# Optimization experiments

Measured on AMD Instinct MI355X. Metric: run time of the kernel, lower is better.

## Reference

```python
"""One inference step of a hybrid streaming encoder layer stack (DEPTH layers).

Each layer (sandwich RMSNorm around every sub-layer, Conformer macaron order):
  h = x + 0.5 * post1(SwiGLU_1(pre1(x)))
  u = pre2(h)
  proj = u @ w_in  (one combined input projection, columns partitioned into
                    [MLA q-latent | MLA kv-latent | MLA rotary key | FoX q | FoX k | FoX v | FoX forget logits])
  head group A: multi-head latent attention (8 heads, low-rank q and kv, decoupled rotary key),
                block-causal over chunks of CHUNK frames
  head group B: forgetting attention (8 heads, no positional encoding, per-frame causal,
                logit[t,s] += sum_{s<j<=t} log f[j])
  h = h + post2(concat(A, B) @ w_out)
  y = h + 0.5 * post3(SwiGLU_2(pre3(h)))

Inputs:
  x_prompt        (BATCH, SEQ, D_MODEL)        first chunks of new streams, positions 0..SEQ-1
  x_sample        (DEC_BATCH, DEC_SEQ, D_MODEL) next frames of running streams, positions PAST_LEN..
  cache_mla_ckv   (DEPTH, DEC_BATCH, PAST_LEN, KV_LORA)       normalised compressed kv latent
  cache_mla_krope (DEPTH, DEC_BATCH, PAST_LEN, ROPE_DIM)      rotated decoupled rotary key
  cache_fox_k     (DEPTH, DEC_BATCH, PAST_LEN, FOX_HEADS, FOX_HEAD_DIM)
  cache_fox_v     (DEPTH, DEC_BATCH, PAST_LEN, FOX_HEADS, FOX_HEAD_DIM)
  cache_fox_logf  (DEPTH, DEC_BATCH, PAST_LEN, FOX_HEADS)     per-row log forget values
  followed by the weights (leading DEPTH axis).

Returns the tuple
  (y_prompt (BATCH, SEQ, D_MODEL), y_sample (DEC_BATCH, DEC_SEQ, D_MODEL),
   new_mla_ckv_prompt (DEPTH, BATCH, SEQ, KV_LORA), new_mla_krope_prompt (DEPTH, BATCH, SEQ, ROPE_DIM),
   new_fox_k_prompt (DEPTH, BATCH, SEQ, FOX_HEADS, FOX_HEAD_DIM), new_fox_v_prompt (same),
   new_fox_logf_prompt (DEPTH, BATCH, SEQ, FOX_HEADS),
   new_mla_ckv_sample (DEPTH, DEC_BATCH, DEC_SEQ, KV_LORA), new_mla_krope_sample (DEPTH, DEC_BATCH, DEC_SEQ, ROPE_DIM),
   new_fox_k_sample (DEPTH, DEC_BATCH, DEC_SEQ, FOX_HEADS, FOX_HEAD_DIM), new_fox_v_sample (same),
   new_fox_logf_sample (DEPTH, DEC_BATCH, DEC_SEQ, FOX_HEADS))
"""
import jax, jax.numpy as jnp
from jax import lax
import numpy as np

D_MODEL = 1024
BATCH = 8
SEQ = 8192
DEPTH = 1
DEC_BATCH = 8
DEC_SEQ = 16
PAST_LEN = 4096

CHUNK = 64
Q_BLOCK = 128
EPS = 1e-6
D_FF = 2816
MLA_HEADS = 8
Q_LORA = 384
KV_LORA = 256
NOPE_DIM = 64
ROPE_DIM = 32
MLA_V_DIM = 64
ROPE_THETA = 10000.0
FOX_HEADS = 8
FOX_HEAD_DIM = 64
FOX_W = FOX_HEADS * FOX_HEAD_DIM
MIX_W = MLA_HEADS * MLA_V_DIM + FOX_W
IN_COLS = Q_LORA + KV_LORA + ROPE_DIM + 3 * FOX_W + FOX_HEADS


def _rmsnorm(x, g):
    x32 = x.astype(jnp.float32)
    y = x32 * lax.rsqrt(jnp.mean(x32 * x32, axis=-1, keepdims=True) + EPS)
    return (y * g.astype(jnp.float32)).astype(x.dtype)


def _swiglu(x, w_gu, w_down):
    gate, up = jnp.split(x @ w_gu, 2, axis=-1)
    return (jax.nn.silu(gate) * up) @ w_down


def _rope(x, pos):
    half = x.shape[-1] // 2
    freqs = ROPE_THETA ** (-jnp.arange(half, dtype=jnp.float32) / half)
    ang = pos.astype(jnp.float32)[:, None] * freqs[None, :]
    cos = jnp.cos(ang)[None, :, None, :]
    sin = jnp.sin(ang)[None, :, None, :]
    x1 = x[..., :half].astype(jnp.float32)
    x2 = x[..., half:].astype(jnp.float32)
    out = jnp.concatenate([x1 * cos - x2 * sin, x1 * sin + x2 * cos], axis=-1)
    return out.astype(x.dtype)


def _attend(q, k, v, q_pos, k_pos, per_frame, lq=None, lk=None):
    """Softmax attention swept over query blocks.
    q (B,Tq,H,dk), k (B,Tk,H,dk), v (B,Tk,H,dv); q_pos (Tq,), k_pos (Tk,).
    per_frame: key s visible iff s <= t; else iff chunk(s) <= chunk(t).
    lq (B,Tq,H), lk (B,Tk,H): cumulative log-forget sums; logit += lq[t] - lk[s]."""
    B, Tq, H, dk = q.shape
    qb = Q_BLOCK if Tq % Q_BLOCK == 0 else Tq
    nb = Tq // qb
    scale = dk ** -0.5
    k_chunk = k_pos // CHUNK
    decay = lq is not None
    lk_t = jnp.swapaxes(lk, 1, 2)[:, :, None, :] if decay else None

    def block(xs):
        qi, pi = xs[0], xs[1]
        s = jnp.einsum('bqhd,bkhd->bhqk', qi, k, preferred_element_type=jnp.float32) * scale
        if per_frame:
            mask = k_pos[None, :] <= pi[:, None]
        else:
            mask = k_chunk[None, :] <= (pi // CHUNK)[:, None]
        if decay:
            li = jnp.swapaxes(xs[2], 1, 2)[..., None]
            s = s + (li - lk_t)
        s = jnp.where(mask[None, None], s, -jnp.inf)
        p = jax.nn.softmax(s, axis=-1)
        return jnp.einsum('bhqk,bkhd->bqhd', p.astype(v.dtype), v)

    xs = (jnp.swapaxes(q.reshape(B, nb, qb, H, dk), 0, 1), q_pos.reshape(nb, qb))
    if decay:
        xs = xs + (jnp.swapaxes(lq.reshape(B, nb, qb, H), 0, 1),)
    o = lax.map(block, xs)
    return jnp.swapaxes(o, 0, 1).reshape(B, Tq, H, v.shape[-1])


def _token_mix(u, q_pos, past, w_in, b_forget, g_q_latent, w_q_up, g_kv_latent, w_kv_up, w_out):
    B, T, _ = u.shape
    proj = u @ w_in
    sizes = (Q_LORA, KV_LORA, ROPE_DIM, FOX_W, FOX_W, FOX_W, FOX_HEADS)
    idx = np.cumsum(sizes)[:-1].tolist()
    c_q, c_kv, k_rope, f_q, f_k, f_v, f_gate = jnp.split(proj, idx, axis=-1)

    q = (_rmsnorm(c_q, g_q_latent) @ w_q_up).reshape(B, T, MLA_HEADS, NOPE_DIM + ROPE_DIM)
    q = jnp.concatenate([q[..., :NOPE_DIM], _rope(q[..., NOPE_DIM:], q_pos)], axis=-1)
    c_kv = _rmsnorm(c_kv, g_kv_latent)
    k_rope = _rope(k_rope[:, :, None, :], q_pos)[:, :, 0, :]

    f_q = f_q.reshape(B, T, FOX_HEADS, FOX_HEAD_DIM)
    f_k = f_k.reshape(B, T, FOX_HEADS, FOX_HEAD_DIM)
    f_v = f_v.reshape(B, T, FOX_HEADS, FOX_HEAD_DIM)
    logf = jax.nn.log_sigmoid(f_gate.astype(jnp.float32) + b_forget.astype(jnp.float32))

    new_rows = (c_kv, k_rope, f_k, f_v, logf)
    if past is None:
        ckv_all, krope_all, fk_all, fv_all, logf_all = new_rows
        k_pos = q_pos
    else:
        p_ckv, p_krope, p_fk, p_fv, p_logf = past
        ckv_all = jnp.concatenate([p_ckv, c_kv], axis=1)
        krope_all = jnp.concatenate([p_krope, k_rope], axis=1)
        fk_all = jnp.concatenate([p_fk, f_k], axis=1)
        fv_all = jnp.concatenate([p_fv, f_v], axis=1)
        logf_all = jnp.concatenate([p_logf.astype(jnp.float32), logf], axis=1)
        k_pos = jnp.arange(ckv_all.shape[1])
    Tk = ckv_all.shape[1]

    kv = (ckv_all @ w_kv_up).reshape(B, Tk, MLA_HEADS, NOPE_DIM + MLA_V_DIM)
    k_mla = jnp.concatenate(
        [kv[..., :NOPE_DIM], jnp.broadcast_to(krope_all[:, :, None, :], (B, Tk, MLA_HEADS, ROPE_DIM))], axis=-1)
    o_mla = _attend(q, k_mla, kv[..., NOPE_DIM:], q_pos, k_pos, per_frame=False)

    lk = jnp.cumsum(logf_all, axis=1)
    lq = lk[:, Tk - T:]
    o_fox = _attend(f_q, fk_all, fv_all, q_pos, k_pos, True, lq, lk)

    o = jnp.concatenate([o_mla.reshape(B, T, -1), o_fox.reshape(B, T, -1)], axis=-1) @ w_out
    return o, new_rows


def setup_inputs(seed: int = 0) -> dict:
    key = jax.random.key(seed)
    ks = jax.random.split(key, 32)
    f32 = jnp.float32

    def nrm(k, shape, scale=1.0):
        return jax.random.normal(k, shape, f32) * scale

    def gain(k, n):
        return 1.0 + 0.02 * jax.random.normal(k, (DEPTH, n), f32)

    return {
        "x_prompt": nrm(ks[0], (BATCH, SEQ, D_MODEL)),
        "x_sample": nrm(ks[1], (DEC_BATCH, DEC_SEQ, D_MODEL)),
        "cache_mla_ckv": nrm(ks[2], (DEPTH, DEC_BATCH, PAST_LEN, KV_LORA)),
        "cache_mla_krope": nrm(ks[3], (DEPTH, DEC_BATCH, PAST_LEN, ROPE_DIM)),
        "cache_fox_k": nrm(ks[4], (DEPTH, DEC_BATCH, PAST_LEN, FOX_HEADS, FOX_HEAD_DIM)),
        "cache_fox_v": nrm(ks[5], (DEPTH, DEC_BATCH, PAST_LEN, FOX_HEADS, FOX_HEAD_DIM)),
        "cache_fox_logf": jax.nn.log_sigmoid(3.0 + nrm(ks[6], (DEPTH, DEC_BATCH, PAST_LEN, FOX_HEADS))),
        "g_ffn1_pre": gain(ks[7], D_MODEL),
        "g_ffn1_post": gain(ks[8], D_MODEL),
        "w_ffn1_gu": nrm(ks[9], (DEPTH, D_MODEL, 2 * D_FF), D_MODEL ** -0.5),
        "w_ffn1_down": nrm(ks[10], (DEPTH, D_FF, D_MODEL), D_FF ** -0.5),
        "g_mix_pre": gain(ks[11], D_MODEL),
        "g_mix_post": gain(ks[12], D_MODEL),
        "w_in": nrm(ks[13], (DEPTH, D_MODEL, IN_COLS), D_MODEL ** -0.5),
        "b_forget": 3.0 + 0.1 * nrm(ks[14], (DEPTH, FOX_HEADS)),
        "g_q_latent": gain(ks[15], Q_LORA),
        "w_q_up": nrm(ks[16], (DEPTH, Q_LORA, MLA_HEADS * (NOPE_DIM + ROPE_DIM)), Q_LORA ** -0.5),
        "g_kv_latent": gain(ks[17], KV_LORA),
        "w_kv_up": nrm(ks[18], (DEPTH, KV_LORA, MLA_HEADS * (NOPE_DIM + MLA_V_DIM)), KV_LORA ** -0.5),
        "w_out": nrm(ks[19], (DEPTH, MIX_W, D_MODEL), MIX_W ** -0.5),
        "g_ffn2_pre": gain(ks[20], D_MODEL),
        "g_ffn2_post": gain(ks[21], D_MODEL),
        "w_ffn2_gu": nrm(ks[22], (DEPTH, D_MODEL, 2 * D_FF), D_MODEL ** -0.5),
        "w_ffn2_down": nrm(ks[23], (DEPTH, D_FF, D_MODEL), D_FF ** -0.5),
    }


def reference(x_prompt, x_sample, cache_mla_ckv, cache_mla_krope, cache_fox_k, cache_fox_v, cache_fox_logf,
              g_ffn1_pre, g_ffn1_post, w_ffn1_gu, w_ffn1_down, g_mix_pre, g_mix_post, w_in, b_forget,
              g_q_latent, w_q_up, g_kv_latent, w_kv_up, w_out, g_ffn2_pre, g_ffn2_post, w_ffn2_gu, w_ffn2_down):
    past_len = cache_mla_ckv.shape[2]
    pos_p = jnp.arange(x_prompt.shape[1])
    pos_s = past_len + jnp.arange(x_sample.shape[1])

    xp, xs = x_prompt, x_sample
    rows_p, rows_s = [], []
    for l in range(DEPTH):
        def layer(x, pos, past):
            h = x + 0.5 * _rmsnorm(
                _swiglu(_rmsnorm(x, g_ffn1_pre[l]), w_ffn1_gu[l], w_ffn1_down[l]), g_ffn1_post[l])
            mix, rows = _token_mix(_rmsnorm(h, g_mix_pre[l]), pos, past, w_in[l], b_forget[l],
                                   g_q_latent[l], w_q_up[l], g_kv_latent[l], w_kv_up[l], w_out[l])
            h = h + _rmsnorm(mix, g_mix_post[l])
            h = h + 0.5 * _rmsnorm(
                _swiglu(_rmsnorm(h, g_ffn2_pre[l]), w_ffn2_gu[l], w_ffn2_down[l]), g_ffn2_post[l])
            return h, rows

        xp, rp = layer(xp, pos_p, None)
        xs, rs = layer(xs, pos_s, (cache_mla_ckv[l], cache_mla_krope[l], cache_fox_k[l],
                                   cache_fox_v[l], cache_fox_logf[l]))
        rows_p.append(rp)
        rows_s.append(rs)

    p_ckv, p_krope, p_fk, p_fv, p_logf = [jnp.stack([r[i] for r in rows_p]) for i in range(5)]
    s_ckv, s_krope, s_fk, s_fv, s_logf = [jnp.stack([r[i] for r in rows_s]) for i in range(5)]
    return (xp, xs, p_ckv, p_krope, p_fk, p_fv, p_logf, s_ckv, s_krope, s_fk, s_fv, s_logf)
```

## Files before the change

### kernel.hip

```cpp
#include <hip/hip_runtime.h>
#include <hip/hip_cooperative_groups.h>
#include <cstdio>
#include <cstdint>
namespace cg = cooperative_groups;
namespace pg8 {
#define PG8_LAS __attribute__((address_space(3)))
typedef unsigned short bf16_t;
typedef short bf16x8 __attribute__((ext_vector_type(8)));
typedef float f32x4 __attribute__((ext_vector_type(4)));
typedef unsigned u32x4 __attribute__((ext_vector_type(4)));
constexpr int BM = 256, BK = 64, HALF = 128, HTB = HALF * BK * 2  , STAGE_BYTES = 8 * HTB, NXCD = 8, WGM = 8;

__host__ __device__ __forceinline__ int lds_byte(int r, int c) { const int st = (r >> 4) * 2 + (c >> 5), rr = r & 15, cc = c & 31, ob = rr * 64 + cc * 2; return st * 1024 + (ob ^ (((ob >> 9) & 1) << 5)); }
__host__ __device__ __forceinline__ void stage_rc(int b, int& R, int& C) { const int st = b / 1024, sb = b % 1024, swz = sb ^ (((sb >> 9) & 1) << 5); R = (st >> 1) * 16 + swz / 64; C = (st & 1) * 32 + (swz % 64) / 2; }
__host__ __device__ __forceinline__ int perm32(int rho) { const int n = rho >> 4, i = rho & 15; return 8 * (i >> 2) + 4 * n + (i & 3); }

struct Unit { int pm, pn; };
struct Gemm { const bf16_t* A; const bf16_t* Bt; int M, N, K; };

struct StaticOrder {
    int nM, nN, nwg, G, c;
    __host__ __device__ void init(int M, int N, int G_, int c_) { nM = M / BM; nN = N / BM; nwg = nM * nN; G = G_; c = c_; }
    __host__ __device__ bool next(int i, Unit& u) const {
        const long L = (long)i * G + c; if (L >= nwg) return false;
// ... 209 lines not shown
__device__ __forceinline__ unsigned f2bf(float f) { unsigned u = __builtin_bit_cast(unsigned, f); return (u + 0x7fffu + ((u >> 16) & 1u)) >> 16; }
__device__ __forceinline__ unsigned pk2(float lo, float hi) { return pg8::cvt_pk_bf16(lo, hi); }
__device__ __forceinline__ float bf2f(unsigned short b) { return __builtin_bit_cast(float, (unsigned)b << 16); }
__device__ __forceinline__ float bflo(unsigned w) { return __builtin_bit_cast(float, w << 16); }
__device__ __forceinline__ float bfhi(unsigned w) { return __builtin_bit_cast(float, w & 0xffff0000u); }
__device__ __forceinline__ float wave_sum(float v) {
#pragma unroll
    for (int o = 1; o < 64; o <<= 1) v += __shfl_xor(v, o);
    return v;
}
__device__ __forceinline__ int keyrow(int n) { return n < NP ? n : NP + ((n - NP) >> 4) * SKEYS + PAST + ((n - NP) & 15); }
__device__ __forceinline__ int rowpos(int n) { return n < NP ? (n & (SEQ - 1)) : PAST + ((n - NP) & 15); }

struct MapId  { __device__ __forceinline__ int col(int c) const { return c; } };
struct MapGU  { __device__ __forceinline__ int col(int c) const { return ((c >> 7) & 1) * DFF + (c >> 8) * 128 + (c & 127); } };
struct MapIn  { __device__ __forceinline__ int col(int c) const { return c < NIN ? c : -1; } };
struct MapQ   { __device__ __forceinline__ int col(int c) const { const int h = c / 96, w = c % 96; if (w < 64) return c; const int p = w - 64; return h * 96 + 64 + ((p & 1) ? (p >> 1) + 16 : (p >> 1)); } };
template <class Map> __device__ __forceinline__ void transpose_w(const float* W, int K, int Nsrc, bf16* WT, int Ndst, Map map, LAS float* scr, int gw, int NGW, int lane) {
    const int nblk = Ndst / 32, items = (K / 64) * nblk;
    for (int it = gw; it < items; it += NGW) {
        const int kb = it / nblk, nb = it % nblk, k0 = 64 * kb, n0 = 32 * nb;
        const int sc = map.col(n0 + (lane & 31));
#pragma unroll 8
        for (int i = 0; i < 32; ++i) { const int kk = 2 * i + (lane >> 5); scr[kk * 33 + (lane & 31)] = sc >= 0 ? W[(size_t)(k0 + kk) * Nsrc + sc] : 0.f; }
        asm volatile("s_waitcnt lgkmcnt(0)" ::: "memory");
        const int c = lane & 7;
#pragma unroll
        for (int j = 0; j < 4; ++j) { const int n = (lane >> 3) + 8 * j; const LAS float* s = scr + (8 * c) * 33 + n;
            u32x4 o; o.x = pk2(s[0 * 33], s[1 * 33]); o.y = pk2(s[2 * 33], s[3 * 33]); o.z = pk2(s[4 * 33], s[5 * 33]); o.w = pk2(s[6 * 33], s[7 * 33]);
            *(u32x4*)(WT + (size_t)(n0 + n) * K + k0 + 8 * c) = o; }
        asm volatile("s_waitcnt lgkmcnt(0)" ::: "memory");
    }
}
__device__ __forceinline__ void rope_cs(int pos, int i, float& c, float& s) {
    double f = 1.0; for (int k = 0; k < i; ++k) f *= 0.56234132519034908;
    const double ang = (double)pos * f;
    const double q = __builtin_rint(ang * 0.63661977236758134);
    const double y = (ang - q * 1.5707963267948966) - q * 6.123233995736766e-17;
    const double y2 = y * y;
    const double sn = y * (1.0 + y2 * (-1.0 / 6 + y2 * (1.0 / 120 + y2 * (-1.0 / 5040 + y2 * (1.0 / 362880 + y2 * (-1.0 / 39916800 + y2 * (1.0 / 6227020800.0)))))));
    const double cs = 1.0 + y2 * (-0.5 + y2 * (1.0 / 24 + y2 * (-1.0 / 720 + y2 * (1.0 / 40320 + y2 * (-1.0 / 3628800 + y2 * (1.0 / 479001600 + y2 * (-1.0 / 87178291200.0)))))));
    const int qi = (int)((long long)q & 3);
    const double cc = (qi == 0) ? cs : (qi == 1) ? -sn : (qi == 2) ? -cs : sn;
    const double ss = (qi == 0) ? sn : (qi == 1) ? cs : (qi == 2) ? -sn : -cs;
    c = (float)cc; s = (float)ss;
}

__device__ __forceinline__ void load16_f32(const float* p, int lane, float (&v)[16]) {
#pragma unroll
    for (int j = 0; j < 2; ++j) { const f32x4 a = *(const f32x4*)(p + 8 * lane + 512 * j), b = *(const f32x4*)(p + 8 * lane + 512 * j + 4);
        v[8 * j + 0] = a[0]; v[8 * j + 1] = a[1]; v[8 * j + 2] = a[2]; v[8 * j + 3] = a[3]; v[8 * j + 4] = b[0]; v[8 * j + 5] = b[1]; v[8 * j + 6] = b[2]; v[8 * j + 7] = b[3]; }
}
__device__ __forceinline__ void load16_bf16(const bf16* p, int lane, float (&v)[16]) {
#pragma unroll
    for (int j = 0; j < 2; ++j) { const u32x4 a = *(const u32x4*)(p + 8 * lane + 512 * j);
        v[8 * j + 0] = bflo(a.x); v[8 * j + 1] = bfhi(a.x); v[8 * j + 2] = bflo(a.y); v[8 * j + 3] = bfhi(a.y); v[8 * j + 4] = bflo(a.z); v[8 * j + 5] = bfhi(a.z); v[8 * j + 6] = bflo(a.w); v[8 * j + 7] = bfhi(a.w); }
}
__device__ __forceinline__ void store16_f32(float* p, int lane, const float (&v)[16]) {
#pragma unroll
    for (int j = 0; j < 2; ++j) { *(f32x4*)(p + 8 * lane + 512 * j) = (f32x4){v[8 * j], v[8 * j + 1], v[8 * j + 2], v[8 * j + 3]}; *(f32x4*)(p + 8 * lane + 512 * j + 4) = (f32x4){v[8 * j + 4], v[8 * j + 5], v[8 * j + 6], v[8 * j + 7]}; }
}
__device__ __forceinline__ void store16_f32_nt(float* p, int lane, const float (&v)[16]) {
#pragma unroll
    for (int j = 0; j < 2; ++j) { __builtin_nontemporal_store((f32x4){v[8 * j], v[8 * j + 1], v[8 * j + 2], v[8 * j + 3]}, (f32x4*)(p + 8 * lane + 512 * j)); __builtin_nontemporal_store((f32x4){v[8 * j + 4], v[8 * j + 5], v[8 * j + 6], v[8 * j + 7]}, (f32x4*)(p + 8 * lane + 512 * j + 4)); }
}
__device__ __forceinline__ void store16_bf16(bf16* p, int lane, const float (&v)[16]) {
// ... 84 lines not shown
        *(unsigned*)(KROPE + ((size_t)NP + b * SKEYS + j) * 32 + 2 * i) = pk2(src[(size_t)row * 32 + i], src[(size_t)row * 32 + 16 + i]); } }
    { const float* src = a.in(I_CLF);
      for (unsigned e = gt; e < 8u * PAST * 8; e += NT) { const unsigned row = e >> 3, h = e & 7; const unsigned b = row >> 12, j = row & 4095; LFS[(size_t)(b * SKEYS + j) * 8 + h] = src[e]; } }
}
__device__ __forceinline__ void scan_item(const float* src, float* dst, int len, LAS float* sm, int tid) {
    const int per = (len + 511) / 512, i0 = tid * per, i1 = min(len, i0 + per);
    float s = 0.f; for (int i = i0; i < i1; ++i) s += src[(size_t)i * 8];
    const int lane = tid & 63, wid = tid >> 6; float inc = s;
#pragma unroll
    for (int o = 1; o < 64; o <<= 1) { const float t = __shfl_up(inc, o); if (lane >= o) inc += t; }
    __syncthreads();
    if (lane == 63) sm[wid] = inc;
    __syncthreads();
    float pre = 0.f; for (int w = 0; w < wid; ++w) pre += sm[w];
    float run = pre + inc - s;
    for (int i = i0; i < i1; ++i) { run += src[(size_t)i * 8]; dst[(size_t)i * 8] = run; }
}

struct AttnUnit { const bf16* Q; const bf16* K; const bf16* KR; const bf16* V; const float* LK; const float* TAB; bf16* O; int qpitch, kpitch, vpitch, nkeys, qpos0, nq; };
constexpr int A_KP = 208, A_VP = 192, A_KB = 64 * A_KP, A_VB = 64 * A_VP, A_STG = A_KB + A_VB + 256, A_WS = 2 * A_STG;
__device__ __forceinline__ int crow(int r, int hi) { return (r & 3) + 8 * (r >> 2) + 4 * hi; }
typedef float f32x2_t __attribute__((ext_vector_type(2))); typedef __bf16 bf16x2_t __attribute__((ext_vector_type(2)));
__device__ __forceinline__ unsigned cvtpk(float lo, float hi) { f32x2_t v = {lo, hi}; bf16x2_t b = __builtin_convertvector(v, bf16x2_t); return __builtin_bit_cast(unsigned, b); }
#define MX3(a, b, c) __builtin_fmaxf(__builtin_fmaxf((a), (b)), (c))
template <int TYPE> __device__ __forceinline__ void attn_unit(LAS unsigned char* lds, const AttnUnit& U) {
    constexpr int ND = TYPE == 0 ? 6 : 4;
    constexpr float SC = (TYPE == 0 ? 0.10206207261596575f : 0.125f) * LOG2E;
    constexpr float THR = 40.0f;
    int tid_ = threadIdx.x; asm volatile("" : "+v"(tid_));
    const int tid = tid_, lane = tid & 63, wid = __builtin_amdgcn_readfirstlane(tid >> 6), r32 = lane & 31, hi = lane >> 5;
    const int NT = (U.qpos0 + (U.nq > 32 ? 256 : 32) - 1) / 64 + 1;
    const bool active = wid * 32 < U.nq;
    const int NTw = active ? (U.qpos0 + 32 * wid + 31) / 64 + 1 : 0;
    LAS float* wsf = (LAS float*)(lds + 6 * 20736) + wid * 64;
    constexpr int PT = 3, NSL = 2 * PT;
#define A_KS(s) ((s) * 12288)
#define A_VS(s) (NSL * 12288 + (s) * 8192)
#define A_BS(s) (NSL * 20480 + (s) * 256)
    const unsigned lds0 = (unsigned)(uintptr_t)lds;
    const int lastrow = U.nkeys - 1 - 64 * (NT - 1);
    const int lr8 = 8 * wid + (lane >> 3);
    const int kch = (lane & 7) ^ ((4 * wid + (lane >> 4)) & 7);
    const int vch = (lane & 7) ^ (((lane >> 4) & 1) * 4);
    const int rr16 = 16 * (wid & 3) + (lane >> 2), rch = (lane & 3) ^ ((lane >> 4) & 3);
    const unsigned voK = (unsigned)(lr8 * U.kpitch * 2 + 16 * kch), voKl = (unsigned)(min(lr8, lastrow) * U.kpitch * 2 + 16 * kch);
    const unsigned voV = (unsigned)(lr8 * U.vpitch * 2 + 16 * vch), voVl = (unsigned)(min(lr8, lastrow) * U.vpitch * 2 + 16 * vch);
    const unsigned voA = TYPE == 0 ? (unsigned)(rr16 * 64 + 16 * rch) : (unsigned)(lane * 32), voAl = TYPE == 0 ? (unsigned)(min(rr16, lastrow) * 64 + 16 * rch) : (unsigned)(min(lane, lastrow) * 32);
#define A_DMA16(vo, sb, dst) do { unsigned keep_; asm volatile("s_mov_b32 %0, m0\n\ts_mov_b32 m0, %3\n\ts_nop 0\n\tglobal_load_lds_dwordx4 %1, %2\n\ts_mov_b32 m0, %0" : "=&s"(keep_) : "v"(vo), "s"(sb), "s"(dst) : "memory"); } while (0)
#define A_DMA4(vo, sb, dst) do { unsigned keep_; asm volatile("s_mov_b32 %0, m0\n\ts_mov_b32 m0, %3\n\ts_nop 0\n\tglobal_load_lds_dword %1, %2\n\ts_mov_b32 m0, %0" : "=&s"(keep_) : "v"(vo), "s"(sb), "s"(dst) : "memory"); } while (0)
#define A_DMAK(t, slot) do { const int tc_ = min((int)(t), NT - 1); const bool l_ = tc_ == NT - 1; \
        const bf16* kb_ = U.K + (size_t)(64 * tc_) * U.kpitch; \
        A_DMA16(l_ ? voKl : voK, kb_, (unsigned)__builtin_amdgcn_readfirstlane(lds0 + A_KS(slot) + wid * 1024)); \
        if (TYPE == 0) { const bf16* rb_ = U.KR + (size_t)(64 * tc_) * 32; A_DMA16(l_ ? voAl : voA, rb_, (unsigned)__builtin_amdgcn_readfirstlane(lds0 + A_KS(slot) + 8192 + (wid & 3) * 1024)); } \
        else { const float* bb_ = U.LK + (size_t)(64 * tc_) * 8; A_DMA4(l_ ? voAl : voA, bb_, (unsigned)__builtin_amdgcn_readfirstlane(lds0 + A_BS(slot))); } } while (0)
#define A_DMAV(t, slot) do { const int tc_ = min((int)(t), NT - 1); const bool l_ = tc_ == NT - 1; const bf16* vb_ = U.V + (size_t)(64 * tc_) * U.vpitch; \
        A_DMA16(l_ ? voVl : voV, vb_, (unsigned)__builtin_amdgcn_readfirstlane(lds0 + A_VS(slot) + wid * 1024)); } while (0)
#define A_SB() __builtin_amdgcn_sched_barrier(0)
#define A_PINW() asm volatile("" : "+v"(pw[0]), "+v"(pw[1]), "+v"(pw[2]), "+v"(pw[3]))
#define A_PINP() asm volatile("" : "+v"(p0), "+v"(p1))
#define A_PK1(c) do { if ((c) < 16) { const int i_ = 2 * (c); pw[(c) >> 2][(c) & 3] = cvtpk(i_ < 16 ? p0[i_ & 15] : p1[i_ & 15], i_ < 16 ? p0[(i_ + 1) & 15] : p1[(i_ + 1) & 15]); } } while (0)
    unsigned kad[ND];
#pragma unroll
    for (int d0 = 0; d0 < ND; ++d0) kad[d0] = lds0 + (d0 < 4 ? r32 * 128 + 16 * ((2 * d0 + hi) ^ ((r32 >> 1) & 7)) : 8192 + r32 * 64 + 16 * ((2 * (d0 - 4) + hi) ^ ((r32 >> 2) & 3)));
    const int vq_ = (lane & 15) >> 2, vp_ = lane & 3, vsw_ = ((vq_ >> 1) & 1) * 4, vck_ = 2 * ((lane >> 4) & 1) + (vp_ >> 1);
    const unsigned vad0 = lds0 + (4 * hi + vq_) * 128 + 16 * (vck_ ^ vsw_) + 8 * (vp_ & 1), vad1 = lds0 + (4 * hi + vq_) * 128 + 16 * ((4 + vck_) ^ vsw_) + 8 * (vp_ & 1);
    const unsigned bad = lds0 + 16 * hi;
#define A_LDK(d0, half) (*(const LAS bf16x8*)(uintptr_t)(kcur[d0] + (half) * ((d0) < 4 ? 32 * 128 : 32 * 64)))
#define A_QKPRE(SK, s0, s1) \
        unsigned kcur[ND]; \
        _Pragma("unroll") for (int d0 = 0; d0 < ND; ++d0) kcur[d0] = kad[d0] + (unsigned)A_KS(SK); \
        if (TYPE == 1) { const float nm_ = -mref; const unsigned bcur = bad + (unsigned)A_BS(SK); \
// ... 20 lines not shown
            if (!(kv + 32 < U.nkeys && (TYPE == 0 || kv + 32 <= qpos))) s1[r] = -INFINITY; } } while (0)
#define A_ROWMAX(s0, s1, mt) do { float ma = MX3(s0[0], s0[1], s1[0]), mb = MX3(s0[2], s0[3], s1[1]); ma = MX3(ma, s1[2], s1[3]); \
        _Pragma("unroll") for (int r = 4; r < 16; r += 4) { ma = MX3(ma, s0[r], s0[r + 1]); mb = MX3(mb, s0[r + 2], s0[r + 3]); ma = MX3(ma, s1[r], s1[r + 1]); mb = MX3(mb, s1[r + 2], s1[r + 3]); } \
        mt = fmaxf(ma, mb); { const auto rr_ = __builtin_amdgcn_permlane32_swap(__float_as_uint(mt), __float_as_uint(mt), false, false); mt = fmaxf(__uint_as_float(rr_[0]), __uint_as_float(rr_[1])); } } while (0)
#define A_TR(a) __builtin_bit_cast(s16x4, __builtin_amdgcn_ds_read_tr16_b64_v4i16((LAS s16x4*)(uintptr_t)(a)))
#define A_VRD(dst0, dst1, kk_, SV) do { const int kvb_ = 32 * ((kk_) >> 1) + 16 * ((kk_) & 1); \
        const s16x4 l0_ = A_TR(vcur0 + kvb_ * 128), h0_ = A_TR(vcur0 + (kvb_ + 8) * 128), l1_ = A_TR(vcur1 + kvb_ * 128), h1_ = A_TR(vcur1 + (kvb_ + 8) * 128); \
        dst0 = (bf16x8){l0_[0], l0_[1], l0_[2], l0_[3], h0_[0], h0_[1], h0_[2], h0_[3]}; dst1 = (bf16x8){l1_[0], l1_[1], l1_[2], l1_[3], h1_[0], h1_[1], h1_[2], h1_[3]}; } while (0)
#define A_EX0(r, sv) p0[r] = __builtin_amdgcn_exp2f(sv[r])
#define A_EX1(r, sv) p1[r] = __builtin_amdgcn_exp2f(sv[r])
#define A_PV(SV, EXPS, s0, s1) do { \
        const unsigned vcur0 = vad0 + (unsigned)A_VS(SV), vcur1 = vad1 + (unsigned)A_VS(SV); \
        bf16x8 va0, va1; A_VRD(va0, va1, 0, SV); \
        A_SB(); \
        _Pragma("unroll") for (int kk = 0; kk < 4; ++kk) { \
            const bf16x8 pk_ = __builtin_bit_cast(bf16x8, pw[kk]); \
            bf16x8 vn0 = va0, vn1 = va1; \
            o2 = __builtin_amdgcn_mfma_f32_32x32x16_bf16(pk_, ones, o2, 0, 0, 0); \
            if (EXPS) { A_EX0(4 * kk, s0); A_EX0(4 * kk + 1, s0); A_EX1(4 * kk, s1); A_PINP(); } \
            if (kk + 1 < 4) A_VRD(vn0, vn1, kk + 1, SV); \
            A_SB(); \
            o0 = __builtin_amdgcn_mfma_f32_32x32x16_bf16(pk_, va0, o0, 0, 0, 0); \
            if (EXPS) { A_EX0(4 * kk + 2, s0); A_EX1(4 * kk + 1, s1); A_EX1(4 * kk + 2, s1); A_PINP(); } \
            A_SB(); \
            o1 = __builtin_amdgcn_mfma_f32_32x32x16_bf16(pk_, va1, o1, 0, 0, 0); \
            if (EXPS) { A_EX0(4 * kk + 3, s0); A_EX1(4 * kk + 3, s1); A_PINP(); } \
            A_SB(); \
            va0 = vn0; va1 = vn1; } } while (0)
    float mref = 0.f;
    f32x16 o0 = {}, o1 = {}, o2 = {}, negm = {}, p0 = {}, p1 = {};
    u32x4 pw[4] = {};
    const bf16x8 ones = {0x3F80, 0x3F80, 0x3F80, 0x3F80, 0x3F80, 0x3F80, 0x3F80, 0x3F80};
#define A_WAITBAR(n) asm volatile("s_waitcnt vmcnt(" #n ") lgkmcnt(0)\n\ts_barrier" ::: "memory")
#pragma unroll
    for (int k = 0; k < PT; ++k) { A_DMAK(k, k); if (k + 1 < PT) A_DMAV(k, k); }
    bf16x8 qf[ND];
    { int qrow = wid * 32 + r32; if (qrow >= U.nq) qrow = U.nq - 1;
      const bf16* qp = U.Q + (size_t)qrow * U.qpitch + hi * 8;
#pragma unroll
      for (int d0 = 0; d0 < ND; ++d0) qf[d0] = *(const GAS bf16x8*)(qp + d0 * 16);
#pragma unroll
      for (int d0 = 0; d0 < ND; ++d0) {
          u32x4 w = __builtin_bit_cast(u32x4, qf[d0]);
          if (TYPE == 0 && d0 >= 4) {
              const float* tb = U.TAB + (size_t)(U.qpos0 + qrow) * 32; const int pb = 8 * (d0 - 4) + 4 * hi; const f32x4 t0 = *(const GAS f32x4*)(tb + 2 * pb), t1 = *(const GAS f32x4*)(tb + 2 * pb + 4);
              { const float x1 = bflo(w.x), x2 = bfhi(w.x); w.x = cvtpk((x1 * t0[0] - x2 * t0[1]) * SC, (x1 * t0[1] + x2 * t0[0]) * SC); }
              { const float x1 = bflo(w.y), x2 = bfhi(w.y); w.y = cvtpk((x1 * t0[2] - x2 * t0[3]) * SC, (x1 * t0[3] + x2 * t0[2]) * SC); }
              { const float x1 = bflo(w.z), x2 = bfhi(w.z); w.z = cvtpk((x1 * t1[0] - x2 * t1[1]) * SC, (x1 * t1[1] + x2 * t1[0]) * SC); }
              { const float x1 = bflo(w.w), x2 = bfhi(w.w); w.w = cvtpk((x1 * t1[2] - x2 * t1[3]) * SC, (x1 * t1[3] + x2 * t1[2]) * SC); }
          } else { w.x = cvtpk(bflo(w.x) * SC, bfhi(w.x) * SC); w.y = cvtpk(bflo(w.y) * SC, bfhi(w.y) * SC); w.z = cvtpk(bflo(w.z) * SC, bfhi(w.z) * SC); w.w = cvtpk(bflo(w.w) * SC, bfhi(w.w) * SC); }
          qf[d0] = __builtin_bit_cast(bf16x8, w); } }
    A_WAITBAR(0);
#define A_SLOT(k) ((sk + (k)) >= NSL ? (sk + (k)) - NSL : (sk + (k)))
#define A_TOP(t, d1_, d2_) do { A_DMAK((t) + PT, A_SLOT(PT)); A_DMAV((t) + PT - 1, A_SLOT(PT - 1)); } while (0)
#define A_BOT() do { if (ph == PT - 1) { A_WAITBAR(0); } } while (0)
    int t = 0, sk = 0, sk2 = NSL - 1, ph = 0;
    const int sk1 = 0; (void)sk1;
#define A_ROT() do { sk2 = sk; sk = (sk + 1 == NSL) ? 0 : sk + 1; ph = (ph + 1 == PT) ? 0 : ph + 1; } while (0)
    {
        if (NTw > 0) {
            f32x16 s0, s1;
            A_QKPRE(sk, s0, s1)
            A_TOP(0, sk2, sk1);
            A_QK(sk, s0, s1, false);
            if (NTw == 1) A_MASK(0, s0, s1);
            float mt; A_ROWMAX(s0, s1, mt);
            mref = mt;
#pragma unroll
            for (int r = 0; r < 16; ++r) { if (TYPE == 0) negm[r] = -mref; p0[r] = __builtin_amdgcn_exp2f(s0[r] - mt); p1[r] = __builtin_amdgcn_exp2f(s1[r] - mt); }
        } else { A_TOP(0, sk2, sk1); }
        A_BOT(); A_ROT();
    }
    for (t = 1; t < NTw; ++t) {
        f32x16 s0, s1;
        A_QKPRE(sk, s0, s1)
        A_TOP(t, sk2, sk1);
        A_QK(sk, s0, s1, true);
        if (t == NTw - 1) A_MASK(t, s0, s1);
        float mt; A_ROWMAX(s0, s1, mt);
        bool resc = false;
        if (__any(mt > THR)) {
            const float dl = fmaxf(mt, 0.f); mref += dl;
#pragma unroll
            for (int r = 0; r < 16; ++r) { s0[r] -= dl; s1[r] -= dl; if (TYPE == 0) negm[r] = -mref; }
            if (hi == 0) wsf[r32] = __builtin_amdgcn_exp2f(-dl);
            resc = true;
        }
        A_PV(sk2, true, s0, s1);
        if (resc) {
            asm volatile("s_waitcnt lgkmcnt(0)" ::: "memory");
#pragma unroll
// ... 15 lines not shown
    asm volatile("s_waitcnt vmcnt(0)" ::: "memory");
    if (active) {
#pragma unroll
        for (int r = 0; r < 16; ++r) { const int q = wid * 32 + crow(r, hi);
            if (q < U.nq) { const float il = __builtin_amdgcn_rcpf(o2[r]); GAS bf16* op = (GAS bf16*)(U.O + (size_t)q * DM + r32); op[0] = (bf16)f2bf(o0[r] * il); op[32] = (bf16)f2bf(o1[r] * il); } }
    }
    __syncthreads();
#undef A_KS
#undef A_VS
#undef A_BS
#undef A_DMA16
#undef A_DMA4
#undef A_DMAK
#undef A_DMAV
#undef A_SB
#undef A_PINW
#undef A_PINP
#undef A_PK1
#undef A_LDK
#undef A_QKPRE
#undef A_QK
#undef A_PACK
#undef A_MASK
#undef A_ROWMAX
#undef A_TR
#undef A_VRD
#undef A_EX0
#undef A_EX1
#undef A_PV
#undef A_WAITBAR
#undef A_TOP
#undef A_BOT
#undef A_ROT
#undef A_SLOT
}
__device__ __forceinline__ void attn_phase(const Ctx& a, LAS unsigned char* lds) {
    unsigned char* ws = a.ws();
    const bf16* PROJ = (const bf16*)(ws + WS_PROJ); const bf16* QM = (const bf16*)(ws + WS_QM); const bf16* KV = (const bf16*)(ws + WS_KV); const bf16* KROPE = (const bf16*)(ws + WS_KROPE);
    const bf16* FKS = (const bf16*)(ws + WS_FKS); const bf16* FVS = (const bf16*)(ws + WS_FVS); const float* LKB = (const float*)(ws + WS_LK); bf16* OB = (bf16*)(ws + WS_XN);
    unsigned* qctr = (unsigned*)(ws + WS_QCTR);
    const int myx = (int)(__builtin_amdgcn_s_getreg((3 << 11) | 20) & 7u);
    LAS int* slot = (LAS int*)(lds + PTR_OFF + 256);
    int qoff = 0;
    for (;;) {
        if (threadIdx.x == 0) {
            int e = -1, x = 0;
            while (qoff < 8) { x = (myx + qoff) & 7; const unsigned v = atomicAdd(qctr + 64 * x, 1u); if (v < 272u) { e = (int)v; break; } ++qoff; }
            slot[0] = e; slot[1] = x;
        }
        __syncthreads();
        const int e = slot[0], x = slot[1];
        __syncthreads();
        if (e < 0) break;
        const int nhalf = e < 256 ? 2 : 1;
        for (int half = 0; half < nhalf; ++half) {
            AttnUnit U; int type; U.TAB = (const float*)(ws + WS_TAB);
            if (e < 256) {
                const int ks = e >> 4, jj = e & 15;
                const int s = x + 8 * ks; type = s >> 6; const int b = (s >> 3) & 7, h = s & 7, qb = half ? 31 - jj : jj; const size_t r0 = (size_t)b * SEQ, q0 = r0 + 256 * qb;
                U.nkeys = SEQ; U.qpos0 = 256 * qb; U.nq = 256;
                if (type == 0) { U.Q = QM + q0 * NQ + 96 * h; U.qpitch = NQ; U.K = KV + r0 * NKV + 128 * h; U.kpitch = NKV; U.KR = KROPE + r0 * 32; U.V = KV + r0 * NKV + 128 * h + 64; U.vpitch = NKV; U.LK = nullptr; U.O = OB + q0 * DM + 64 * h; }
                else { U.Q = PROJ + q0 * NINP + C_FQ + 64 * h; U.qpitch = NINP; U.K = PROJ + r0 * NINP + C_FK + 64 * h; U.kpitch = NINP; U.KR = nullptr; U.V = PROJ + r0 * NINP + C_FV + 64 * h; U.vpitch = NINP; U.LK = LKB + r0 * 8 + h; U.O = OB + q0 * DM + 512 + 64 * h; }
            } else {
                const int j = e - 256; type = j >> 3; const int b = j & 7, h = x; const size_t q0 = (size_t)NP + 16 * b, r0 = (size_t)NP + (size_t)b * SKEYS;
                U.nkeys = SKEYS; U.qpos0 = PAST; U.nq = DSEQ;
                if (type == 0) { U.Q = QM + q0 * NQ + 96 * h; U.qpitch = NQ; U.K = KV + r0 * NKV + 128 * h; U.kpitch = NKV; U.KR = KROPE + r0 * 32; U.V = KV + r0 * NKV + 128 * h + 64; U.vpitch = NKV; U.LK = nullptr; U.O = OB + q0 * DM + 64 * h; }
                else { U.Q = PROJ + q0 * NINP + C_FQ + 64 * h; U.qpitch = NINP; U.K = FKS + (size_t)b * SKEYS * 512 + 64 * h; U.kpitch = 512; U.KR = nullptr; U.V = FVS + (size_t)b * SKEYS * 512 + 64 * h; U.vpitch = 512; U.LK = LKB + r0 * 8 + h; U.O = OB + q0 * DM + 512 + 64 * h; }
// ... 62 lines not shown
            const unsigned og = xb_add(&bar[XB_TOP], 1u);
            const unsigned tg = og / nx;
            if (og + 1u == (tg + 1u) * nx) xb_add(&bar[XB_TOPGEN], 1u);
            else XB_SPIN(xb_ld(&bar[XB_TOPGEN]) == tg, bar);
            __builtin_amdgcn_fence(__ATOMIC_ACQUIRE, "agent");
            xb_add(&bar[XB_XGEN(b.x)], 1u);
            asm volatile("s_waitcnt vmcnt(0)" ::: "memory");
        } else {
            XB_SPIN(xb_ld(&bar[XB_XGEN(b.x)]) == gen, bar);
            __builtin_amdgcn_fence(__ATOMIC_ACQUIRE, "agent");
            asm volatile("s_waitcnt vmcnt(0)" ::: "memory");
        }
    }
    __syncthreads();
}

__device__ __forceinline__ void blk_signal(unsigned* flag) { __threadfence(); __syncthreads(); if (threadIdx.x == 0) __hip_atomic_fetch_add(flag, 1u, __ATOMIC_RELEASE, __HIP_MEMORY_SCOPE_AGENT); }
__device__ __forceinline__ void blk_wait(unsigned* flag, unsigned n) {
    if (threadIdx.x == 0) { while (__hip_atomic_load(flag, __ATOMIC_ACQUIRE, __HIP_MEMORY_SCOPE_AGENT) < n) __builtin_amdgcn_s_sleep(8); }
    __syncthreads(); __threadfence();
}
__global__ void __launch_bounds__(512, 2) mega_fwd(Args a) {
    extern __shared__ __attribute__((aligned(16))) unsigned char lds_raw[];
    LAS unsigned char* lds = (LAS unsigned char*)lds_raw;
    cg::grid_group grid = cg::this_grid();
#define PH_IDS() int tid_l_ = threadIdx.x; asm volatile("" : "+v"(tid_l_)); const int tid = tid_l_, lane = tid & 63, wave = __builtin_amdgcn_readfirstlane(tid >> 6), gw = blockIdx.x * 8 + wave, NGW = gridDim.x * 8; (void)tid; (void)lane; (void)wave; (void)gw; (void)NGW
    { const unsigned long long* ka = (const unsigned long long*)__builtin_amdgcn_kernarg_segment_ptr(); const int tid = threadIdx.x;
      if (tid < 26) *(LAS unsigned long long*)(lds + PTR_OFF + 8 * tid) = ka[tid];
      if (tid < 2) *(LAS unsigned*)(lds + PTR_OFF + 512 + 4 * tid) = 0u; }
    __syncthreads();
    const Ctx c{lds};
#define WSP(T, off) ((T*)(c.ws() + (off)))
    { PH_IDS(); LAS float* scr = (LAS float*)(lds + wave * 16384);
      transpose_w(c.in(I_W1GU), DM, NGU, WSP(bf16, WS_WGU1), NGU, MapGU(), scr, gw, NGW, lane);
      transpose_w(c.in(I_W1D), DFF, DM, WSP(bf16, WS_WD1), DM, MapId(), scr, gw, NGW, lane);
      transpose_w(c.in(I_W2GU), DM, NGU, WSP(bf16, WS_WGU2), NGU, MapGU(), scr, gw, NGW, lane);
      transpose_w(c.in(I_W2D), DFF, DM, WSP(bf16, WS_WD2), DM, MapId(), scr, gw, NGW, lane);
      transpose_w(c.in(I_WIN), DM, NIN, WSP(bf16, WS_WIN), NINP, MapIn(), scr, gw, NGW, lane);
      transpose_w(c.in(I_WQ), QLORA, NQ, WSP(bf16, WS_WQ), NQ, MapQ(), scr, gw, NGW, lane);
      transpose_w(c.in(I_WKV), KVLORA, NKV, WSP(bf16, WS_WKV), NKV, MapId(), scr, gw, NGW, lane);
      transpose_w(c.in(I_WO), DM, DM, WSP(bf16, WS_WO), DM, MapId(), scr, gw, NGW, lane);
      { float* TAB = WSP(float, WS_TAB); for (int e = gw * 64 + lane; e < SEQ * 16; e += NGW * 64) { float cc, ss; rope_cs(e >> 4, e & 15, cc, ss); TAB[2 * e] = cc; TAB[2 * e + 1] = ss; } }
      if (blockIdx.x == 0 && tid < 16) WSP(unsigned, WS_QCTR)[64 * tid] = 0u;
      if (blockIdx.x == 1) { for (int w = tid; w < XCD_BAR_WORDS; w += 512) WSP(unsigned, WS_BAR)[w] = 0u; }
      rp_norm_only(c, c.in(I_G1PRE), WSP(bf16, WS_XN), gw, NGW, lane); }
    grid.sync();
    const XcdBarrier xbar = xcd_barrier_post(WSP(unsigned, WS_BAR), (volatile LAS unsigned*)(lds + PTR_OFF + 512));
#define GSYNC() xcd_barrier(xbar)
#define FLAG(i) (WSP(unsigned, WS_QCTR) + 512 + 64 * (i))
#define SROW(T, off, ld) (WSP(T, off) + (size_t)NP * (ld))
    run_gemm(lds, WSP(bf16, WS_XN), WSP(bf16, WS_WGU1), MPAD, NGU, DM, pg8::EpiSwiGLU{WSP(bf16, WS_ACT), DFF});
    GSYNC();
    run_gemm(lds, WSP(bf16, WS_ACT), WSP(bf16, WS_WD1), NP, DM, DFF, pg8::EpiStore{WSP(bf16, WS_D), DM});
    GSYNC();
    if (blockIdx.x < 4) {
        run_gemm(lds, SROW(bf16, WS_ACT, DFF), WSP(bf16, WS_WD1), 256, DM, DFF, pg8::EpiStore{SROW(bf16, WS_D, DM), DM}); blk_signal(FLAG(1));
        { blk_wait(FLAG(1), 4); PH_IDS(); rp_residual(c, true, false, WSP(bf16, WS_D), 0.5f, c.in(I_G1POST), c.in(I_GMPRE), c.out(), WSP(bf16, WS_XN), NP, NTOK, gw, 4 * 8, lane); }
    } else { PH_IDS(); rp_residual(c, true, false, WSP(bf16, WS_D), 0.5f, c.in(I_G1POST), c.in(I_GMPRE), c.out(), WSP(bf16, WS_XN), 0, NP, gw - 4 * 8, NGW - 4 * 8, lane);
    }
    GSYNC();
    run_gemm(lds, WSP(bf16, WS_XN), WSP(bf16, WS_WIN), NP, NINP, DM, pg8::EpiStore{WSP(bf16, WS_PROJ), NINP});
    GSYNC();
    if (blockIdx.x < 9) {
        run_gemm(lds, SROW(bf16, WS_XN, DM), WSP(bf16, WS_WIN), 256, NINP, DM, pg8::EpiStore{SROW(bf16, WS_PROJ, NINP), NINP});
        blk_signal(FLAG(2));
        { blk_wait(FLAG(2), 9); PH_IDS(); rp_mix(c, NP, NTOK, false, gw, 9 * 8, lane); }
    } else { PH_IDS(); rp_mix(c, 0, NP, true, gw - 9 * 8, NGW - 9 * 8, lane); }
    GSYNC();
    run_gemm(lds, WSP(bf16, WS_CQN), WSP(bf16, WS_WQ), MPAD, NQ, QLORA, pg8::EpiStore{WSP(bf16, WS_QM), NQ});
    run_gemm(lds, WSP(bf16, WS_CKVN), WSP(bf16, WS_WKV), KPAD, NKV, KVLORA, pg8::EpiStore{WSP(bf16, WS_KV), NKV});
    for (int i = blockIdx.x; i < 128; i += gridDim.x) {
        PH_IDS(); const int b = (i >> 3) & 7, h = i & 7;
        if (i < 64) scan_item(c.out() + O_LFP + (size_t)b * SEQ * 8 + h, WSP(float, WS_LK) + (size_t)b * SEQ * 8 + h, SEQ, (LAS float*)lds, tid);
        else scan_item(WSP(float, WS_LFS) + (size_t)b * SKEYS * 8 + h, WSP(float, WS_LK) + ((size_t)NP + (size_t)b * SKEYS) * 8 + h, SKEYS, (LAS float*)lds, tid);
// ... 49 lines not shown
```

Measured before the change: 5.153 ms.

## Vectorize weight transpose loads and rework attention K/V prefetch ring to four slots

Adds a transpose variant that reads the fp32 weights with 16-byte vector loads, eight rows per lane, instead of scalar strided loads. It is applied to the identity and gate/up mapped weights but not to the irregular in/q maps. Separately, the attention K/V DMA pipeline moves from a 3-deep, 6-slot rotating schedule to a 4-slot ring that issues two tiles of K and V every other iteration and barriers on odd iterations. This reduces LDS use and the number of barriers, at the cost of burstier prefetch and possibly less latency hiding.

```diff
diff --git a/kernel.hip b/kernel.hip
--- a/kernel.hip
+++ b/kernel.hip
@@ -265,6 +265,26 @@
         asm volatile("s_waitcnt lgkmcnt(0)" ::: "memory");
     }
 }
+template <class Map> __device__ __forceinline__ void transpose_w4(const float* W, int K, int Nsrc, bf16* WT, int Ndst, Map map, LAS float* scr, int gw, int NGW, int lane) {
+    const int nblk = Ndst / 32, items = (K / 64) * nblk;
+    const int kq = lane >> 3, c4 = lane & 7;
+    for (int it = gw; it < items; it += NGW) {
+        const int kb = it / nblk, nb = it % nblk, k0 = 64 * kb, n0 = 32 * nb;
+        const float* src = W + (size_t)(k0 + kq) * Nsrc + map.col(n0) + 4 * c4;
+        f32x4 v[8];
+#pragma unroll
+        for (int i = 0; i < 8; ++i) v[i] = *(const GAS f32x4*)(src + (size_t)(8 * i) * Nsrc);
+#pragma unroll
+        for (int i = 0; i < 8; ++i) { LAS float* d = scr + (8 * i + kq) * 33 + 4 * c4; d[0] = v[i][0]; d[1] = v[i][1]; d[2] = v[i][2]; d[3] = v[i][3]; }
+        asm volatile("s_waitcnt lgkmcnt(0)" ::: "memory");
+        const int c = lane & 7;
+#pragma unroll
+        for (int j = 0; j < 4; ++j) { const int n = (lane >> 3) + 8 * j; const LAS float* s = scr + (8 * c) * 33 + n;
+            u32x4 o; o.x = pk2(s[0 * 33], s[1 * 33]); o.y = pk2(s[2 * 33], s[3 * 33]); o.z = pk2(s[4 * 33], s[5 * 33]); o.w = pk2(s[6 * 33], s[7 * 33]);
+            *(GAS u32x4*)(WT + (size_t)(n0 + n) * K + k0 + 8 * c) = o; }
+        asm volatile("s_waitcnt lgkmcnt(0)" ::: "memory");
+    }
+}
 __device__ __forceinline__ void rope_cs(int pos, int i, float& c, float& s) {
     double f = 1.0; for (int k = 0; k < i; ++k) f *= 0.56234132519034908;
     const double ang = (double)pos * f;
@@ -415,11 +435,10 @@
     const int NT = (U.qpos0 + (U.nq > 32 ? 256 : 32) - 1) / 64 + 1;
     const bool active = wid * 32 < U.nq;
     const int NTw = active ? (U.qpos0 + 32 * wid + 31) / 64 + 1 : 0;
-    LAS float* wsf = (LAS float*)(lds + 6 * 20736) + wid * 64;
-    constexpr int PT = 3, NSL = 2 * PT;
+    LAS float* wsf = (LAS float*)(lds + 82944) + wid * 64;
 #define A_KS(s) ((s) * 12288)
-#define A_VS(s) (NSL * 12288 + (s) * 8192)
-#define A_BS(s) (NSL * 20480 + (s) * 256)
+#define A_VS(s) (49152 + (s) * 8192)
+#define A_BS(s) (81920 + (s) * 256)
     const unsigned lds0 = (unsigned)(uintptr_t)lds;
     const int lastrow = U.nkeys - 1 - 64 * (NT - 1);
     const int lr8 = 8 * wid + (lane >> 3);
@@ -506,8 +525,7 @@
     u32x4 pw[4] = {};
     const bf16x8 ones = {0x3F80, 0x3F80, 0x3F80, 0x3F80, 0x3F80, 0x3F80, 0x3F80, 0x3F80};
 #define A_WAITBAR(n) asm volatile("s_waitcnt vmcnt(" #n ") lgkmcnt(0)\n\ts_barrier" ::: "memory")
-#pragma unroll
-    for (int k = 0; k < PT; ++k) { A_DMAK(k, k); if (k + 1 < PT) A_DMAV(k, k); }
+    A_DMAK(0, 0); A_DMAK(1, 1); A_DMAV(0, 0);
     bf16x8 qf[ND];
     { int qrow = wid * 32 + r32; if (qrow >= U.nq) qrow = U.nq - 1;
       const bf16* qp = U.Q + (size_t)qrow * U.qpitch + hi * 8;
@@ -525,12 +543,11 @@
           } else { w.x = cvtpk(bflo(w.x) * SC, bfhi(w.x) * SC); w.y = cvtpk(bflo(w.y) * SC, bfhi(w.y) * SC); w.z = cvtpk(bflo(w.z) * SC, bfhi(w.z) * SC); w.w = cvtpk(bflo(w.w) * SC, bfhi(w.w) * SC); }
           qf[d0] = __builtin_bit_cast(bf16x8, w); } }
     A_WAITBAR(0);
-#define A_SLOT(k) ((sk + (k)) >= NSL ? (sk + (k)) - NSL : (sk + (k)))
-#define A_TOP(t, d1_, d2_) do { A_DMAK((t) + PT, A_SLOT(PT)); A_DMAV((t) + PT - 1, A_SLOT(PT - 1)); } while (0)
-#define A_BOT() do { if (ph == PT - 1) { A_WAITBAR(0); } } while (0)
-    int t = 0, sk = 0, sk2 = NSL - 1, ph = 0;
+#define A_TOP(t, d1_, d2_) do { if ((((t)) & 1) == 0) { A_DMAK((t) + 2, ((t) + 2) & 3); A_DMAK((t) + 3, ((t) + 3) & 3); A_DMAV((t) + 1, ((t) + 1) & 3); A_DMAV((t) + 2, ((t) + 2) & 3); } } while (0)
+#define A_BOT() do { if (t & 1) { A_WAITBAR(0); } } while (0)
+    int t = 0, sk = 0, sk2 = 3;
     const int sk1 = 0; (void)sk1;
-#define A_ROT() do { sk2 = sk; sk = (sk + 1 == NSL) ? 0 : sk + 1; ph = (ph + 1 == PT) ? 0 : ph + 1; } while (0)
+#define A_ROT() do { sk = (t + 1) & 3; sk2 = t & 3; } while (0)
     {
         if (NTw > 0) {
             f32x16 s0, s1;
@@ -612,7 +629,6 @@
 #undef A_TOP
 #undef A_BOT
 #undef A_ROT
-#undef A_SLOT
 }
 __device__ __forceinline__ void attn_phase(const Ctx& a, LAS unsigned char* lds) {
     unsigned char* ws = a.ws();
@@ -741,14 +757,14 @@
     const Ctx c{lds};
 #define WSP(T, off) ((T*)(c.ws() + (off)))
     { PH_IDS(); LAS float* scr = (LAS float*)(lds + wave * 16384);
-      transpose_w(c.in(I_W1GU), DM, NGU, WSP(bf16, WS_WGU1), NGU, MapGU(), scr, gw, NGW, lane);
-      transpose_w(c.in(I_W1D), DFF, DM, WSP(bf16, WS_WD1), DM, MapId(), scr, gw, NGW, lane);
-      transpose_w(c.in(I_W2GU), DM, NGU, WSP(bf16, WS_WGU2), NGU, MapGU(), scr, gw, NGW, lane);
-      transpose_w(c.in(I_W2D), DFF, DM, WSP(bf16, WS_WD2), DM, MapId(), scr, gw, NGW, lane);
+      transpose_w4(c.in(I_W1GU), DM, NGU, WSP(bf16, WS_WGU1), NGU, MapGU(), scr, gw, NGW, lane);
+      transpose_w4(c.in(I_W1D), DFF, DM, WSP(bf16, WS_WD1), DM, MapId(), scr, gw, NGW, lane);
+      transpose_w4(c.in(I_W2GU), DM, NGU, WSP(bf16, WS_WGU2), NGU, MapGU(), scr, gw, NGW, lane);
+      transpose_w4(c.in(I_W2D), DFF, DM, WSP(bf16, WS_WD2), DM, MapId(), scr, gw, NGW, lane);
       transpose_w(c.in(I_WIN), DM, NIN, WSP(bf16, WS_WIN), NINP, MapIn(), scr, gw, NGW, lane);
       transpose_w(c.in(I_WQ), QLORA, NQ, WSP(bf16, WS_WQ), NQ, MapQ(), scr, gw, NGW, lane);
-      transpose_w(c.in(I_WKV), KVLORA, NKV, WSP(bf16, WS_WKV), NKV, MapId(), scr, gw, NGW, lane);
-      transpose_w(c.in(I_WO), DM, DM, WSP(bf16, WS_WO), DM, MapId(), scr, gw, NGW, lane);
+      transpose_w4(c.in(I_WKV), KVLORA, NKV, WSP(bf16, WS_WKV), NKV, MapId(), scr, gw, NGW, lane);
+      transpose_w4(c.in(I_WO), DM, DM, WSP(bf16, WS_WO), DM, MapId(), scr, gw, NGW, lane);
       { float* TAB = WSP(float, WS_TAB); for (int e = gw * 64 + lane; e < SEQ * 16; e += NGW * 64) { float cc, ss; rope_cs(e >> 4, e & 15, cc, ss); TAB[2 * e] = cc; TAB[2 * e + 1] = ss; } }
       if (blockIdx.x == 0 && tid < 16) WSP(unsigned, WS_QCTR)[64 * tid] = 0u;
       if (blockIdx.x == 1) { for (int w = tid; w < XCD_BAR_WORDS; w += 512) WSP(unsigned, WS_BAR)[w] = 0u; }
```

Result: no change. 5.086 ms (-1.3%).
